# Kernel optimization log

Measured on AMD Instinct MI355X. Metric: run time of the kernel, lower is better.

The kernel has to match this reference:

```python
import math
import jax
import jax.numpy as jnp
from jax import lax
import numpy as np

D_MODEL = 2048
BATCH = 4
SEQ = 2048
DEPTH = 4

GRID_W = 64
CTX_LEN = 256
HEAD_DIM = 128
N_HEADS_TOTAL = D_MODEL // HEAD_DIM
MLA_HEADS = N_HEADS_TOTAL // 2
MLA_NOPE_DIM = 128
MLA_ROPE_DIM = 64
MLA_QK_DIM = MLA_NOPE_DIM + MLA_ROPE_DIM
MLA_V_DIM = HEAD_DIM
MLA_KV_RANK = 512
NA_HEADS = N_HEADS_TOTAL - MLA_HEADS
NA_DIM = HEAD_DIM
NA_KH = 8
NA_KW = 16
EV_IN_WIDTH = MLA_HEADS * MLA_QK_DIM + MLA_KV_RANK + MLA_ROPE_DIM + 3 * NA_HEADS * NA_DIM
ATTN_BLOCK = 128
ROPE_THETA = 10000.0
HGRN_WIDTH = D_MODEL // 2
HGRN_HEADS = HGRN_WIDTH // HEAD_DIM
HGRN_DK = HEAD_DIM
HGRN_DV = HEAD_DIM
HGRN_CHUNK = 64
FORGET_FLOOR = 1e-30
HYENA_WIDTH = D_MODEL - HGRN_WIDTH
HYENA_SHORT = 3
HYENA_EMB = 33
HYENA_BANDS = (HYENA_EMB - 1) // 2
HYENA_FILT_HIDDEN = 64
HYENA_DECAY_TARGET = 1e-2
HYENA_FAST_PCT = 0.3
HYENA_SLOW_PCT = 1.5
OD_IN_WIDTH = 5 * HGRN_WIDTH + 3 * HYENA_WIDTH
MLP_HIDDEN = 4 * D_MODEL
N_EVEN = (DEPTH + 1) // 2
N_ODD = DEPTH // 2
NORM_EPS = 1e-6
NEG_INF = -1e30
F32 = jnp.float32


def rmsnorm(x, g):
    xf = x.astype(F32)
    y = xf * lax.rsqrt(jnp.mean(xf * xf, axis=-1, keepdims=True) + NORM_EPS)
    return (y * g.astype(F32)).astype(x.dtype)


def modulate(x, shift, scale):
    return x * (1.0 + scale) + shift


def rope_1d(x, pos):
    d = x.shape[-1]
    inv_freq = ROPE_THETA ** (-jnp.arange(0, d, 2, dtype=F32) / d)
    ang = pos.astype(F32)[:, None] * inv_freq[None, :]
    cos, sin = jnp.cos(ang)[:, None, :], jnp.sin(ang)[:, None, :]
    x1, x2 = x[..., : d // 2].astype(F32), x[..., d // 2:].astype(F32)
    return jnp.concatenate([x1 * cos - x2 * sin, x2 * cos + x1 * sin], -1).astype(x.dtype)


def rope_2d(x, rows, cols):
    half = x.shape[-1] // 2
    return jnp.concatenate([rope_1d(x[..., :half], rows), rope_1d(x[..., half:], cols)], -1)


def softmax_attend(q, k, v, scale):
    s = jnp.einsum("bhqd,bhkd->bhqk", q, k).astype(F32) * scale
    p = jax.nn.softmax(s, axis=-1).astype(v.dtype)
    return jnp.einsum("bhqk,bhke->bhqe", p, v)


def blocked_attend(q, k, v, scale):
    b, h, n_q, d = q.shape
    n_blk = n_q // ATTN_BLOCK
    qb = q.reshape(b, h, n_blk, ATTN_BLOCK, d).transpose(2, 0, 1, 3, 4)
    ob = lax.map(lambda qi: softmax_attend(qi, k, v, scale), qb)
    return ob.transpose(1, 2, 0, 3, 4).reshape(b, h, n_q, v.shape[-1])


def merge_heads(*outs):
    return jnp.concatenate([o.transpose(0, 2, 1, 3).reshape(o.shape[0], o.shape[2], -1) for o in outs], -1)


def even_heads(p, kv_norm_g, w_ukv, grid_pos):
    b, n, _ = p.shape
    sizes = [MLA_HEADS * MLA_QK_DIM, MLA_KV_RANK, MLA_ROPE_DIM, NA_HEADS * NA_DIM, NA_HEADS * NA_DIM]
    cuts = [int(s) for s in np.cumsum(sizes)]
    q_mla, c_kv, k_pe, q_na, k_na, v_na = jnp.split(p, cuts, axis=-1)
    q = q_mla.reshape(b, n, MLA_HEADS, MLA_QK_DIM)
    q_nope, q_pe = q[..., :MLA_NOPE_DIM], q[..., MLA_NOPE_DIM:]
    k_pe = k_pe[:, :, None, :]
    if grid_pos is not None:
        q_pe = rope_2d(q_pe, *grid_pos)
        k_pe = rope_2d(k_pe, *grid_pos)
    kv = (rmsnorm(c_kv, kv_norm_g) @ w_ukv).reshape(b, n, MLA_HEADS, MLA_NOPE_DIM + MLA_V_DIM)
    k_nope, v = kv[..., :MLA_NOPE_DIM], kv[..., MLA_NOPE_DIM:]
    q = jnp.concatenate([q_nope, q_pe], -1)
    k = jnp.concatenate([k_nope, jnp.broadcast_to(k_pe, (b, n, MLA_HEADS, MLA_ROPE_DIM))], -1)
    bhld = lambda t: t.transpose(0, 2, 1, 3)
    na = lambda t: t.reshape(b, n, NA_HEADS, NA_DIM).transpose(0, 2, 1, 3)
    return bhld(q), bhld(k), bhld(v), na(q_na), na(k_na), na(v_na)


def neighbourhood_attend(q, k, v, k_ctx, v_ctx, rel_bias):
    b, h, n, d = q.shape
    n_rows = n // GRID_W
    kh = min(NA_KH, n_rows)
    r = np.arange(n_rows)
    col = np.arange(GRID_W)
    row_idx = np.clip(r - kh // 2, 0, n_rows - kh)[:, None] + np.arange(kh)[None, :]
    col_start = np.clip(col - NA_KW // 2, 0, GRID_W - NA_KW)
    col_mask = (col[None, :] >= col_start[:, None]) & (col[None, :] < col_start[:, None] + NA_KW)
    row_off = row_idx - r[:, None] + (NA_KH - 1)
    col_off = np.clip(col[None, :] - col[:, None], 1 - NA_KW, NA_KW - 1) + (NA_KW - 1)
    qg = q.reshape(b, h, n_rows, GRID_W, d)
    k_band = k.reshape(b, h, n_rows, GRID_W, d)[:, :, row_idx]
    v_band = v.reshape(b, h, n_rows, GRID_W, d)[:, :, row_idx]
    scale = d ** -0.5
    bias = rel_bias[:, row_off[:, None, :, None], col_off[None, :, None, :]].astype(F32)
    s_nb = jnp.einsum("bhrqd,bhrkwd->bhrqkw", qg, k_band).astype(F32) * scale + bias
    s_nb = jnp.where(col_mask[:, None, :], s_nb, NEG_INF)
    s_ctx = jnp.einsum("bhrqd,bhcd->bhrqc", qg, k_ctx).astype(F32) * scale
    s = jnp.concatenate([s_nb.reshape(b, h, n_rows, GRID_W, kh * GRID_W), s_ctx], -1)
    p = jax.nn.softmax(s, axis=-1).astype(v.dtype)
    p_nb = p[..., : kh * GRID_W].reshape(b, h, n_rows, GRID_W, kh, GRID_W)
    o = (jnp.einsum("bhrqkw,bhrkwd->bhrqd", p_nb, v_band)
         + jnp.einsum("bhrqc,bhcd->bhrqd", p[..., kh * GRID_W:], v_ctx))
    return o.reshape(b, h, n, d)


def even_mixer(a_lat, a_ctx, w_in, kv_norm_g, w_ukv, rel_bias, ctx_out):
    n = a_lat.shape[1]
    pos = jnp.arange(n)
    grid = (pos // GRID_W, pos % GRID_W)
    q_l, k_l, v_l, qn_l, kn_l, vn_l = even_heads(a_lat @ w_in, kv_norm_g, w_ukv, grid)
    q_c, k_c, v_c, qn_c, kn_c, vn_c = even_heads(a_ctx @ w_in, kv_norm_g, w_ukv, None)
    mla_scale = MLA_QK_DIM ** -0.5
    o_mla = blocked_attend(q_l, jnp.concatenate([k_c, k_l], 2), jnp.concatenate([v_c, v_l], 2), mla_scale)
    o_na = neighbourhood_attend(qn_l, kn_l, vn_l, kn_c, vn_c, rel_bias)
    y_lat = merge_heads(o_mla, o_na)
    if not ctx_out:
        return y_lat, None
    y_ctx = merge_heads(softmax_attend(q_c, k_c, v_c, mla_scale),
                        softmax_attend(qn_c, kn_c, vn_c, NA_DIM ** -0.5))
    return y_lat, y_ctx


def gla_chunked(q, v, log_f, s0):
    b, h, n, dk = q.shape
    dv = v.shape[-1]
    n_chunks = n // HGRN_CHUNK
    k = -jnp.expm1(log_f)
    chunks = lambda t: t.reshape(b, h, n_chunks, HGRN_CHUNK, t.shape[-1]).transpose(2, 0, 1, 3, 4)
    causal = jnp.tril(jnp.ones((HGRN_CHUNK, HGRN_CHUNK), dtype=bool))[:, :, None]

    def step(state, inp):
        qc, kc, vc, fc = inp
        cum = jnp.cumsum(fc, axis=2)
        diff = jnp.where(causal, cum[:, :, :, None, :] - cum[:, :, None, :, :], 0.0)
        decay = jnp.where(causal, jnp.exp(diff), 0.0)
        scores = jnp.einsum("bhtd,bhsd,bhtsd->bhts", qc, kc, decay)
        o = (jnp.einsum("bhtd,bhde->bhte", qc * jnp.exp(cum), state)
             + jnp.einsum("bhts,bhse->bhte", scores, vc))
        last = cum[:, :, -1:, :]
        state = (jnp.exp(last[:, :, 0, :])[..., None] * state
                 + jnp.einsum("bhsd,bhse->bhde", kc * jnp.exp(last - cum), vc))
        return state, o

    s_fin, o = lax.scan(step, s0, (chunks(q), chunks(k), chunks(v), chunks(log_f)))
    return o.transpose(1, 2, 0, 3, 4).reshape(b, h, n, dv), s_fin


def log_forget(z, lb):
    f = lb + (1.0 - lb) * jax.nn.sigmoid(z.astype(F32))
    return jnp.log(jnp.maximum(f, FORGET_FLOOR))


def hgrn2_bidir(p_lat, p_ctx, lb_fwd, lb_bwd, norm_g, ctx_out):
    def heads(t):
        b_, n_, _ = t.shape
        return t.astype(F32).reshape(b_, n_, HGRN_HEADS, -1).transpose(0, 2, 1, 3)

    def prep(p):
        q, i, zf, zb, g = jnp.split(p, 5, axis=-1)
        return (heads(jax.nn.silu(q)), heads(i), heads(log_forget(zf, lb_fwd)),
                heads(log_forget(zb, lb_bwd)), g)

    def readout(o, g):
        b_, h_, n_, dv = o.shape
        o = rmsnorm(o, norm_g.reshape(HGRN_HEADS, 1, HGRN_DV)).transpose(0, 2, 1, 3).reshape(b_, n_, h_ * dv)
        return (o * jax.nn.silu(g.astype(F32))).astype(g.dtype)

    rev = lambda t: jnp.flip(t, axis=2)
    q_l, i_l, lff_l, lfb_l, g_l = prep(p_lat)
    q_c, i_c, lff_c, lfb_c, g_c = prep(p_ctx)
    s0 = jnp.zeros((p_ctx.shape[0], HGRN_HEADS, HGRN_DK, HGRN_DV), F32)
    o_cf, s_cf = gla_chunked(q_c, i_c, lff_c, s0)
    o_lf, _ = gla_chunked(q_l, i_l, lff_l, s_cf)
    o_cb, s_cb = gla_chunked(rev(q_c), rev(i_c), rev(lfb_c), s0)
    o_lb, _ = gla_chunked(rev(q_l), rev(i_l), rev(lfb_l), s_cb)
    y_lat = readout(o_lf + rev(o_lb), g_l)
    y_ctx = readout(o_cf + rev(o_cb), g_c) if ctx_out else None
    return y_lat, y_ctx


def short_conv(u, w, bias):
    n = u.shape[1]
    pad = HYENA_SHORT // 2
    up = jnp.pad(u, ((0, 0), (pad, HYENA_SHORT - 1 - pad), (0, 0)))
    out = bias
    for j in range(HYENA_SHORT):
        out = out + up[:, j:j + n] * w[j]
    return out


def hyena_filter(n, w1, b1, w2, b2, w3, b3, freq, w_out):
    pos = jnp.arange(n, dtype=F32)
    t = pos / max(n - 1, 1)
    bands = jnp.linspace(1e-4, HYENA_BANDS - 1, HYENA_BANDS, dtype=F32)
    ang = (2.0 * math.pi / n) * pos[:, None] * bands[None, :]
    z = jnp.concatenate([t[:, None], jnp.cos(ang), -jnp.sin(ang)], -1)
    fr = freq.astype(F32)
    hdn = jnp.sin(fr * (z @ w1.astype(F32) + b1.astype(F32)))
    hdn = jnp.sin(fr * (hdn @ w2.astype(F32) + b2.astype(F32)))
    hdn = jnp.sin(fr * (hdn @ w3.astype(F32) + b3.astype(F32)))
    filt = hdn @ w_out.astype(F32)
# ... rest of the reference not shown
```

## Files before the change

kernel.hip:

```cpp
#include <hip/hip_runtime.h>
#include <stdint.h>
#include <stdio.h>
#include <string.h>

#ifndef MK_MULTI
#define MK_MULTI 0
#endif

constexpr int D = 2048, NB = 4, SEQ = 2048, CTXL = 256, DEPTH = 4;
constexpr int MLAT = NB * SEQ, MCTX = NB * CTXL, MTOT = MLAT + MCTX;
constexpr int EVW = 5184, EVP = 5376, ODW = 8192, HID = 8192;
constexpr int NTHR = 512;
constexpr float NORM_EPS = 1e-6f;

#define XB_TMO      128
#define XB_XCNT(j)  (256  + 64 * (j))
#define XB_XSUB(j)  (1280 + 64 * (j))
#define XB_XGEN(j)  (2304 + 64 * (j))
#define XB_TOP      3328
#define XB_TOPGEN   3392
#define XCD_BAR_WORDS 3456
#define XB_SPIN_CAP (1u << 23)
#define LAS __attribute__((address_space(3)))

// ... 100 lines not shown
constexpr size_t WS_QN    = al256(WS_VM + (size_t)MTOT * 1024 * 2);
constexpr size_t WS_KN    = al256(WS_QN + (size_t)MTOT * 1024 * 2);
constexpr size_t WS_VN    = al256(WS_KN + (size_t)MTOT * 1024 * 2);
constexpr size_t WS_KF    = al256(WS_VN + (size_t)MTOT * 1024 * 2);
constexpr size_t WS_CKV   = al256(WS_KF + (size_t)2 * 1024 * 4096 * 8);
constexpr size_t WS_KPE   = al256(WS_CKV + (size_t)MTOT * 512 * 2);
constexpr size_t WS_HQ    = al256(WS_KPE + (size_t)MTOT * 256 * 2);
constexpr size_t WS_HU    = al256(WS_HQ + (size_t)64 * 36 * 64 * 128 * 2);
constexpr size_t WS_HE    = al256(WS_HU + (size_t)64 * 36 * 128 * 128 * 2);
constexpr size_t WS_SSQ   = al256(WS_HE + (size_t)64 * 36 * 3 * 128 * 4);
constexpr size_t WS_END   = al256(WS_SSQ + (size_t)MTOT * 8 * 4);
static_assert(WS_END <= (size_t)4 * DEPTH * D * 6 * D * 4, "workspace layout exceeds the guaranteed 4 x largest-input size");

constexpr int LDS_BYTES = 152 * 1024;
constexpr int LDS_BARW_OFF = LDS_BYTES - 16;

__device__ __forceinline__ int tid_opaque() { int t = threadIdx.x; asm volatile("" : "+v"(t)); return t; }
__device__ __forceinline__ float silu_f(float x) { return x / (1.0f + __expf(-x)); }
__device__ __forceinline__ float sigmoid_f(float x) { return 1.0f / (1.0f + __expf(-x)); }
__device__ __forceinline__ float wave_sum(float v) {
#pragma unroll
    for (int o = 32; o >= 1; o >>= 1) v += __shfl_xor(v, o);
    return v;
}
__device__ __forceinline__ int mod_row(int r) { return r < MLAT ? (r >> 11) : 4; }
typedef __bf16 bf16x2_v __attribute__((ext_vector_type(2)));
typedef float f32x2_v __attribute__((ext_vector_type(2)));
__device__ __forceinline__ unsigned cvt_pk_bf16(float lo, float hi) { const f32x2_v v = {lo, hi}; const bf16x2_v r = __builtin_convertvector(v, bf16x2_v); return __builtin_bit_cast(unsigned, r); }
__device__ __forceinline__ float bf2f(bf16_t x) { return __uint_as_float((unsigned)x << 16); }
__device__ __forceinline__ float bflo(unsigned w) { return __uint_as_float(w << 16); }
__device__ __forceinline__ float bfhi(unsigned w) { return __uint_as_float(w & 0xffff0000u); }
__device__ __forceinline__ bf16_t f2bf(float f) { return (bf16_t)(cvt_pk_bf16(f, 0.f) & 0xffffu); }

__device__ __forceinline__ void phase_adaln(KP P, float* lds, int l, int cu, int ncu) {
    const int tid = tid_opaque();
    float* sv = lds;
    float* red = lds + 5 * D;
    __syncthreads();
    for (int i = tid; i < 5 * D; i += NTHR) {
        const int r = i / D, k = i % D;
        const float v = r < 4 ? P->c[r * D + k] : P->c_ctx[k];
        sv[i] = silu_f(v);
    }
    __syncthreads();
    const int ng = tid & 15, ks = tid >> 4;
    for (int unit = cu; unit < 192; unit += ncu) {
        const int n0 = unit * 64;
        float acc[5][4];
#pragma unroll
        for (int r = 0; r < 5; ++r)
#pragma unroll
            for (int j = 0; j < 4; ++j) acc[r][j] = 0.f;
        const float* wp = P->ada_w + ((size_t)l * D + ks * 64) * (6 * D) + n0 + ng * 4;
#pragma unroll 16
        for (int k = 0; k < 64; ++k) {
            const float4 w4 = *(const float4*)(wp + (size_t)k * (6 * D));
#pragma unroll
            for (int r = 0; r < 5; ++r) {
                const float s2 = sv[r * D + ks * 64 + k];
                acc[r][0] += s2 * w4.x; acc[r][1] += s2 * w4.y; acc[r][2] += s2 * w4.z; acc[r][3] += s2 * w4.w;
            }
        }
#pragma unroll
        for (int r = 0; r < 5; ++r)
#pragma unroll
            for (int j = 0; j < 4; ++j) red[(ks * 5 + r) * 64 + ng * 4 + j] = acc[r][j];
        __syncthreads();
        if (tid < 320) {
            const int r = tid >> 6, n = tid & 63;
            float s2 = 0.f;
            for (int k2 = 0; k2 < 32; ++k2) s2 += red[(k2 * 5 + r) * 64 + n];
            P->mod[((size_t)l * 5 + r) * (6 * D) + n0 + n] = s2 + P->ada_b[l * 6 * D + n0 + n];
        }
        __syncthreads();
    }
}

__device__ __forceinline__ void phase_prologue(KP P, float* lds) {
    const int tid = tid_opaque(), nb = gridDim.x, bid = blockIdx.x;
    {
        const float4* sx = (const float4*)P->x; float4* dh = (float4*)P->h;
        const size_t n4 = (size_t)MLAT * D / 4;
        for (size_t i = (size_t)bid * NTHR + tid; i < n4; i += (size_t)nb * NTHR) dh[i] = sx[i];
        const float4* sc = (const float4*)P->ctx; float4* dc = (float4*)(P->h + (size_t)MLAT * D);
        const size_t m4 = (size_t)MCTX * D / 4;
        for (size_t i = (size_t)bid * NTHR + tid; i < m4; i += (size_t)nb * NTHR) dc[i] = sc[i];
    }
    if (bid == 0) {
        for (int i = tid; i < 1024; i += NTHR) {
            const int pos = i >> 4, fi = i & 15;
            const float inv = powf(10000.0f, -(float)fi / 16.0f);
            const float ang = (float)pos * inv;
            P->rope[2 * i] = cosf(ang); P->rope[2 * i + 1] = sinf(ang);
        }
    }
    if (bid == 1 % nb) {
        for (int i = tid; i < 2 * 1024; i += NTHR) {
            const int dir = i >> 10, c = i & 1023;
            const float l0 = P->lb_logits[(dir * 2 + 0) * 1024 + c], l1 = P->lb_logits[(dir * 2 + 1) * 1024 + c];
            const float mx = fmaxf(l0, l1), e0 = expf(l0 - mx), e1 = expf(l1 - mx);
            const float p1 = e1 / (e0 + e1);
            P->lb[(dir * 2 + 0) * 1024 + c] = 0.0f;
            P->lb[(dir * 2 + 1) * 1024 + c] = p1;
        }
    }
    phase_adaln(P, lds, 0, bid, nb);
    {
        float* zv = lds;
        float* h1 = lds + 8 * 33;
        float* h2 = h1 + 8 * 64;
        float* h3 = h2 + 8 * 64;
        constexpr int NBL = SEQ / 8, NBC = CTXL / 8, NU = 2 * (NBL + NBC);
        const int pl = tid >> 6, j = tid & 63;
        for (int unit = bid; unit < NU; unit += nb) {
            const int o = unit / (NBL + NBC); const int rem = unit % (NBL + NBC);
            const bool isl = rem < NBL; const int n = isl ? SEQ : CTXL; const int pos0 = (isl ? rem : rem - NBL) * 8;
            __syncthreads();
            if (tid < 8 * 33) {
                const int p2 = tid / 33, i = tid % 33; const int pos = pos0 + p2;
                float v;
                if (i == 0) v = (float)pos / (float)(n - 1);
                else {
                    const int bi = (i - 1) & 15;
                    const float band = 1e-4f + (float)bi * ((15.0f - 1e-4f) / 15.0f);
                    const float ang = (float)(2.0 * 3.14159265358979323846 / (double)n) * (float)pos * band;
                    v = (i <= 16) ? cosf(ang) : -sinf(ang);
                }
                zv[p2 * 33 + i] = v;
            }
            __syncthreads();
            const float fr = P->ffreq[o * 64 + j];
            { float s = P->fb1[o * 64 + j];
              for (int i = 0; i < 33; ++i) s += zv[pl * 33 + i] * P->fw1[(o * 33 + i) * 64 + j];
              h1[pl * 64 + j] = sinf(fr * s); }
            __syncthreads();
            { float s = P->fb2[o * 64 + j];
#pragma unroll 8
              for (int i = 0; i < 64; ++i) s += h1[pl * 64 + i] * P->fw2[(o * 64 + i) * 64 + j];
              h2[pl * 64 + j] = sinf(fr * s); }
// ... 10 lines not shown
                for (int p2 = 0; p2 < 8; ++p2) acc[q][p2] = 0.f;
#pragma unroll 2
            for (int i = 0; i < 64; ++i) {
                float wv[4];
#pragma unroll
                for (int q = 0; q < 4; ++q) wv[q] = P->fwout[(o * 64 + i) * 2048 + tid + q * NTHR];
#pragma unroll
                for (int p2 = 0; p2 < 8; ++p2) { const float hv = h3[p2 * 64 + i];
#pragma unroll
                    for (int q = 0; q < 4; ++q) acc[q][p2] += hv * wv[q]; }
            }
#pragma unroll
            for (int q = 0; q < 4; ++q) {
                const int nn = tid + q * NTHR, dirn = nn >> 10, ch = nn & 1023;
                const float delta = 3.0701134573253944f + (float)ch * ((15.350567286626972f - 3.0701134573253944f) / 1023.0f);
#pragma unroll
                for (int p2 = 0; p2 < 8; ++p2) {
                    const int pos = pos0 + p2; const float t = (float)pos / (float)(n - 1);
                    float* dst = isl ? P->filt_lat + (((size_t)o * 2 + dirn) * SEQ + pos) * 1024 + ch
                                     : P->filt_ctx + (((size_t)o * 2 + dirn) * CTXL + pos) * 1024 + ch;
                    *dst = acc[q][p2] * expf(-t * delta);
                }
            }
        }
    }
}

__device__ __forceinline__ void phase_norm(KP P, int l, int which, int M, bool fold, bool zero_ssq) {
    const int tid = tid_opaque(), lane = tid & 63, w = tid >> 6;
    (void)zero_ssq;
    const float* g = (which == 0 ? P->norm_mix_g : P->norm_mlp_g) + l * D;
    for (int row = blockIdx.x * 8 + w; row < M; row += gridDim.x * 8) {
        float* hr = P->h + (size_t)row * D;
        float4 v[8]; float ss = 0.f;
#pragma unroll
        for (int i = 0; i < 8; ++i) v[i] = *(const float4*)(hr + i * 256 + lane * 4);
        if (fold && row >= MLAT) {
            const float* sl = P->kv + (size_t)(row - MLAT) * D;
#pragma unroll
            for (int ks = 0; ks < 8; ++ks)
#pragma unroll
                for (int i = 0; i < 8; ++i) { const float4 a = *(const float4*)(sl + (size_t)ks * MCTX * D + i * 256 + lane * 4); v[i].x += a.x; v[i].y += a.y; v[i].z += a.z; v[i].w += a.w; }
#pragma unroll
            for (int i = 0; i < 8; ++i) *(float4*)(hr + i * 256 + lane * 4) = v[i];
        }
#pragma unroll
        for (int i = 0; i < 8; ++i) ss += v[i].x * v[i].x + v[i].y * v[i].y + v[i].z * v[i].z + v[i].w * v[i].w;
        ss = wave_sum(ss);
        const float rstd = rsqrtf(ss * (1.0f / D) + NORM_EPS);
        const float* mr = P->mod + ((size_t)l * 5 + mod_row(row)) * (6 * D) + (which == 0 ? 0 : 3 * D);
        bf16_t* ar = P->a + (size_t)row * D;
#pragma unroll
        for (int i = 0; i < 8; ++i) {
            const int col = i * 256 + lane * 4;
            const float4 gg = *(const float4*)(g + col), sh = *(const float4*)(mr + col), sc = *(const float4*)(mr + D + col);
            float4 o;
            o.x = v[i].x * rstd * gg.x * (1.0f + sc.x) + sh.x;
            o.y = v[i].y * rstd * gg.y * (1.0f + sc.y) + sh.y;
            o.z = v[i].z * rstd * gg.z * (1.0f + sc.z) + sh.z;
            o.w = v[i].w * rstd * gg.w * (1.0f + sc.w) + sh.w;
            uint2 pk; pk.x = cvt_pk_bf16(o.x, o.y); pk.y = cvt_pk_bf16(o.z, o.w);
            *(uint2*)(ar + col) = pk;
        }
    }
}

namespace pg8 {
#define PG8_LAS __attribute__((address_space(3)))
typedef short bf16x8 __attribute__((ext_vector_type(8)));
// ... 116 lines not shown
    PG8_WAIT_V(0);
    if (wr == 0) PG8_BAR;
    PG8_BAR;
#undef PG8_SA
#undef PG8_SB
#undef PG8_STAGE
#undef PG8_LDA
#undef PG8_LDB
#undef PG8_MMA
#undef PG8_WAIT_V
#undef PG8_WAIT_L
#undef PG8_BAR
#undef PG8_SCHED
}
}

struct EpiStoreF32 {
    static constexpr bool PERM = false;
    float* C; int ldc;
    __device__ __forceinline__ void operator()(const pg8::f32x4 (&acc)[2][2][4][2], const pg8::Unit& u, int wr, int wc, int fr, int fq) const {
        const int row0 = u.pm * 256 + wr * 64 + fr, col0 = u.pn * 256 + wc * 32 + 4 * fq;
#pragma unroll
        for (int ai = 0; ai < 2; ++ai)
#pragma unroll
            for (int m = 0; m < 4; ++m) { float* rowp = C + (size_t)(row0 + ai * 128 + m * 16) * ldc + col0;
#pragma unroll
                for (int bj = 0; bj < 2; ++bj)
#pragma unroll
                    for (int n = 0; n < 2; ++n) *(pg8::f32x4*)(rowp + bj * 128 + n * 16) = acc[ai][bj][m][n]; }
    }
};
struct EpiResid {
    static constexpr bool PERM = false;
    float* h; const float* gate; float* slab;
    __device__ __forceinline__ void operator()(const pg8::f32x4 (&acc)[2][2][4][2], const pg8::Unit& u, int wr, int wc, int fr, int fq) const {
        const int row0 = u.pm * 256 + wr * 64 + fr, col0 = u.pn * 256 + wc * 32 + 4 * fq;
#pragma unroll
        for (int ai = 0; ai < 2; ++ai)
#pragma unroll
            for (int m = 0; m < 4; ++m) { const int row = row0 + ai * 128 + m * 16; float* rowp = h + (size_t)row * D + col0; const float* gp = gate + (size_t)mod_row(row) * (6 * D) + col0;
#pragma unroll
                for (int bj = 0; bj < 2; ++bj)
#pragma unroll
                    for (int n = 0; n < 2; ++n) { const pg8::f32x4 gt = *(const pg8::f32x4*)(gp + bj * 128 + n * 16); const pg8::f32x4 v = gt * acc[ai][bj][m][n]; float* q = rowp + bj * 128 + n * 16;
                        if (u.atomic) { *(pg8::f32x4*)(slab + ((size_t)(u.k0 / u.nk) * MCTX + (row - MLAT)) * D + col0 + bj * 128 + n * 16) = v; }
                        else { const pg8::f32x4 hv = *(const pg8::f32x4*)q; *(pg8::f32x4*)q = hv + v; } } }
    }
};
struct EpiRelu2Bf16 {
    static constexpr bool PERM = true;
    bf16_t* O; int ldc;
    __device__ __forceinline__ void operator()(const pg8::f32x4 (&acc)[2][2][4][2], const pg8::Unit& u, int wr, int wc, int fr, int fq) const {
        const int row0 = u.pm * 256 + wr * 64 + fr, col0 = u.pn * 256 + wc * 32 + 8 * fq;
#pragma unroll
        for (int ai = 0; ai < 2; ++ai)
#pragma unroll
            for (int m = 0; m < 4; ++m) { bf16_t* rowp = O + (size_t)(row0 + ai * 128 + m * 16) * ldc + col0;
#pragma unroll
                for (int bj = 0; bj < 2; ++bj) { pg8::f32x4 v0 = acc[ai][bj][m][0], v1 = acc[ai][bj][m][1];
#pragma unroll
                    for (int j = 0; j < 4; ++j) { const float a0 = fmaxf(v0[j], 0.f), a1 = fmaxf(v1[j], 0.f); v0[j] = a0 * a0; v1[j] = a1 * a1; }
                    pg8::u32x4 w; w.x = cvt_pk_bf16(v0[0], v0[1]); w.y = cvt_pk_bf16(v0[2], v0[3]); w.z = cvt_pk_bf16(v1[0], v1[1]); w.w = cvt_pk_bf16(v1[2], v1[3]);
                    *(pg8::u32x4*)(rowp + bj * 128) = w; } }
    }
};
template <class F> __device__ __forceinline__ void epi_bf16_rows(const pg8::f32x4 (&acc)[2][2][4][2], int row0, const F& dst) {
#pragma unroll
    for (int ai = 0; ai < 2; ++ai)
#pragma unroll
        for (int m = 0; m < 4; ++m) { const int row = row0 + ai * 128 + m * 16;
#pragma unroll
            for (int bj = 0; bj < 2; ++bj) { const pg8::f32x4 v0 = acc[ai][bj][m][0], v1 = acc[ai][bj][m][1];
                pg8::u32x4 w; w.x = cvt_pk_bf16(v0[0], v0[1]); w.y = cvt_pk_bf16(v0[2], v0[3]); w.z = cvt_pk_bf16(v1[0], v1[1]); w.w = cvt_pk_bf16(v1[2], v1[3]);
                *(pg8::u32x4*)dst(row, bj) = w; } }
}
struct EpiStoreBf16 {
    static constexpr bool PERM = true;
    bf16_t* O; int ldc;
    __device__ __forceinline__ void operator()(const pg8::f32x4 (&acc)[2][2][4][2], const pg8::Unit& u, int wr, int wc, int fr, int fq) const {
// ... 33 lines not shown
#pragma unroll
        for (int ai = 0; ai < 2; ++ai)
#pragma unroll
            for (int m = 0; m < 4; ++m) { const int row = row0 + ai * 128 + m * 16; const pg8::f32x4 sa = *(const pg8::f32x4*)(ssq + (size_t)row * 8), sb = *(const pg8::f32x4*)(ssq + (size_t)row * 8 + 4);
                const float rs = rsqrtf((((sa[0] + sa[1]) + (sa[2] + sa[3])) + ((sb[0] + sb[1]) + (sb[2] + sb[3]))) * (1.0f / 512.0f) + NORM_EPS);
#pragma unroll
                for (int bj = 0; bj < 2; ++bj) { const pg8::f32x4 v0 = acc[ai][bj][m][0] * rs, v1 = acc[ai][bj][m][1] * rs;
                    pg8::u32x4 w; w.x = cvt_pk_bf16(v0[0], v0[1]); w.y = cvt_pk_bf16(v0[2], v0[3]); w.z = cvt_pk_bf16(v1[0], v1[1]); w.w = cvt_pk_bf16(v1[2], v1[3]);
                    *(pg8::u32x4*)(bj == 0 ? kb + (size_t)row * 1536 : vb + (size_t)row * 1024) = w; } }
    }
};
template <class Epi> __device__ __forceinline__ void run_gemm(LAS unsigned char* lds, const bf16_t* A, const bf16_t* Bt, int M, int N, int K, const Epi& E) {
    pg8::Gemm g{A, Bt, M, N, K}; pg8::StaticOrder S; S.init(M, N, K, (int)gridDim.x, (int)blockIdx.x);
    pg8::gemm_phase<Epi, pg8::StaticOrder>(lds, g, S, E);
}
template <class Epi> __device__ __forceinline__ void run_gemm_split(LAS unsigned char* lds, const bf16_t* A, const bf16_t* Bt, int M, int N, int K, const Epi& E) {
    pg8::Gemm g{A, Bt, M, N, K}; pg8::SplitOrder S; S.init(M, N, K, (int)gridDim.x, (int)blockIdx.x);
    pg8::gemm_phase<Epi, pg8::SplitOrder>(lds, g, S, E);
}

struct WtTile { const float* W; bf16_t* Wt; const float* rs; int K, N, k0, n0, ns; };
__device__ __forceinline__ WtTile wt_tile(KP P, int unit) {
    WtTile r; int t; r.rs = nullptr;
    if (unit < 1344)      { const int j = unit / 672;          t = unit % 672;           r.W = P->ev_w_in + (size_t)j * D * EVW; r.Wt = P->wt_ev + (size_t)j * EVP * D; r.K = D; r.N = EVW; }
    else if (unit < 3392) { const int j = (unit - 1344) / 1024; t = (unit - 1344) % 1024; r.W = P->od_w_in + (size_t)j * D * ODW; r.Wt = P->wt_od + (size_t)j * ODW * D; r.K = D; r.N = ODW; }
    else if (unit < 3520) { const int j = (unit - 3392) / 64;   t = (unit - 3392) % 64;   r.W = P->w_ukv + (size_t)j * 512 * D;   r.Wt = P->wt_ukv + (size_t)j * D * 512;  r.K = 512; r.N = D; r.rs = P->kv_norm_g + j * 512; }
    else if (unit < 4544) { const int j = (unit - 3520) / 256;  t = (unit - 3520) % 256;  r.W = P->w_out + (size_t)j * D * D;     r.Wt = P->wt_out + (size_t)j * D * D;    r.K = D; r.N = D; }
    else if (unit < 8640) { const int j = (unit - 4544) / 1024; t = (unit - 4544) % 1024; r.W = P->mlp_w1 + (size_t)j * D * HID;  r.Wt = P->wt_w1 + (size_t)j * HID * D;   r.K = D; r.N = HID; }
    else                  { const int j = (unit - 8640) / 1024; t = (unit - 8640) % 1024; r.W = P->mlp_w2 + (size_t)j * HID * D;  r.Wt = P->wt_w2 + (size_t)j * D * HID;   r.K = HID; r.N = D; }
    const int nkt = r.K / 256; r.k0 = (t % nkt) * 256; r.n0 = (t / nkt) * 64;
    r.ns = r.n0; if (unit < 1344) r.ns = r.n0 < 2048 ? r.n0 : (r.n0 < 5120 ? r.n0 + 64 : (r.n0 < 5184 ? r.n0 - 5120 + 2048 : r.N));
    return r;
}
template <int MODE> __device__ __forceinline__ void phase_convert_weights(KP P, float* ldsf, int cu, int ncu) {
    unsigned* T = (unsigned*)ldsf;
    const int tid = tid_opaque();
    constexpr int NTILES = MODE == 0 ? 12736 - 1280 : (MODE == 1 ? 256 : 1024);
#define WT_MAP(j_) (MODE == 0 ? ((j_) < 4032 ? (j_) : ((j_) < 4032 + 2304 ? (j_) + 256 : (j_) + 1280)) : (MODE == 1 ? 4032 + (j_) : 6592 + (j_)))
    float4 r0[4], r1[4];
#define WT_LOAD(u_) do { const WtTile q_ = wt_tile(P, WT_MAP(u_)); _Pragma("unroll") for (int i = 0; i < 4; ++i) { const int idx = tid + i * NTHR, c4 = idx & 15, kp = idx >> 4; \
        if (q_.ns + c4 * 4 < q_.N) { const float* src = q_.W + (size_t)(q_.k0 + 2 * kp) * q_.N + q_.ns + c4 * 4; r0[i] = *(const float4*)src; r1[i] = *(const float4*)(src + q_.N); \
            if (q_.rs) { const float g0_ = q_.rs[q_.k0 + 2 * kp], g1_ = q_.rs[q_.k0 + 2 * kp + 1]; r0[i].x *= g0_; r0[i].y *= g0_; r0[i].z *= g0_; r0[i].w *= g0_; r1[i].x *= g1_; r1[i].y *= g1_; r1[i].z *= g1_; r1[i].w *= g1_; } } \
        else { r0[i] = make_float4(0.f, 0.f, 0.f, 0.f); r1[i] = r0[i]; } } } while (0)
    int unit = cu;
    if (unit < NTILES) WT_LOAD(unit);
    for (; unit < NTILES; unit += ncu) {
        __syncthreads();
#pragma unroll
        for (int i = 0; i < 4; ++i) {
            const int idx = tid + i * NTHR, c4 = idx & 15, kp = idx >> 4;
            T[(c4 * 4 + 0) * 129 + kp] = cvt_pk_bf16(r0[i].x, r1[i].x);
            T[(c4 * 4 + 1) * 129 + kp] = cvt_pk_bf16(r0[i].y, r1[i].y);
            T[(c4 * 4 + 2) * 129 + kp] = cvt_pk_bf16(r0[i].z, r1[i].z);
            T[(c4 * 4 + 3) * 129 + kp] = cvt_pk_bf16(r0[i].w, r1[i].w);
        }
        if (unit + ncu < NTILES) WT_LOAD(unit + ncu);
        __syncthreads();
        const WtTile q = wt_tile(P, WT_MAP(unit));
#pragma unroll
        for (int i = 0; i < 4; ++i) {
            const int idx = tid + i * NTHR, kc = idx & 31, n = idx >> 5;
            uint4 w; w.x = T[n * 129 + kc * 4 + 0]; w.y = T[n * 129 + kc * 4 + 1]; w.z = T[n * 129 + kc * 4 + 2]; w.w = T[n * 129 + kc * 4 + 3];
            *(uint4*)(q.Wt + (size_t)(q.n0 + n) * q.K + q.k0 + kc * 8) = w;
        }
    }
#undef WT_LOAD
#undef WT_MAP
    __syncthreads();
}

__device__ __forceinline__ void phase_ckvnorm(KP P, int e) {
    const int tid = tid_opaque(), lane = tid & 63, w = tid >> 6;
    const float* g = P->kv_norm_g + e * 512;
    for (int row = blockIdx.x * 8 + w; row < MTOT; row += gridDim.x * 8) {
        const uint4 x = *(const uint4*)(P->ckv + (size_t)row * 512 + lane * 8);
        float v[8] = {bflo(x.x), bfhi(x.x), bflo(x.y), bfhi(x.y), bflo(x.z), bfhi(x.z), bflo(x.w), bfhi(x.w)};
        float ss = 0.f;
#pragma unroll
        for (int j = 0; j < 8; ++j) ss += v[j] * v[j];
        ss = wave_sum(ss);
        const float rstd = rsqrtf(ss * (1.0f / 512.0f) + NORM_EPS);
        const float4 g0 = *(const float4*)(g + lane * 8), g1 = *(const float4*)(g + lane * 8 + 4);
        uint4 o; o.x = cvt_pk_bf16(v[0] * rstd * g0.x, v[1] * rstd * g0.y); o.y = cvt_pk_bf16(v[2] * rstd * g0.z, v[3] * rstd * g0.w);
        o.z = cvt_pk_bf16(v[4] * rstd * g1.x, v[5] * rstd * g1.y); o.w = cvt_pk_bf16(v[6] * rstd * g1.z, v[7] * rstd * g1.w);
        *(uint4*)(P->ckvn + (size_t)row * 512 + lane * 8) = o;
    }
}
__device__ __forceinline__ void rope_pair(const bf16_t* src, int dd, int pos, const float* rope, bool lat, uint4& oa, uint4& ob) {
    const uint4 xa = *(const uint4*)(src + dd), xb = *(const uint4*)(src + dd + 16);
    if (!lat) { oa = xa; ob = xb; return; }
    const float a[8] = {bflo(xa.x), bfhi(xa.x), bflo(xa.y), bfhi(xa.y), bflo(xa.z), bfhi(xa.z), bflo(xa.w), bfhi(xa.w)};
    const float b[8] = {bflo(xb.x), bfhi(xb.x), bflo(xb.y), bfhi(xb.y), bflo(xb.z), bfhi(xb.z), bflo(xb.w), bfhi(xb.w)};
    float ra[8], rb[8]; const int i0 = dd & 15;
#pragma unroll
    for (int j = 0; j < 8; ++j) { const float cs = rope[(pos * 16 + i0 + j) * 2], sn = rope[(pos * 16 + i0 + j) * 2 + 1]; ra[j] = a[j] * cs - b[j] * sn; rb[j] = b[j] * cs + a[j] * sn; }
    oa.x = cvt_pk_bf16(ra[0], ra[1]); oa.y = cvt_pk_bf16(ra[2], ra[3]); oa.z = cvt_pk_bf16(ra[4], ra[5]); oa.w = cvt_pk_bf16(ra[6], ra[7]);
    ob.x = cvt_pk_bf16(rb[0], rb[1]); ob.y = cvt_pk_bf16(rb[2], rb[3]); ob.z = cvt_pk_bf16(rb[4], rb[5]); ob.w = cvt_pk_bf16(rb[6], rb[7]);
}
__device__ __forceinline__ void phase_rope_fix(KP P) {
    const size_t total = (size_t)MTOT * 36;
    for (size_t it = (size_t)blockIdx.x * NTHR + tid_opaque(); it < total; it += (size_t)gridDim.x * NTHR) {
// ... 562 lines not shown
#pragma unroll
        for (int i = 0; i < 8; ++i) { v[i] = *(const float4*)(hr + i * 256 + lane * 4); ss += v[i].x * v[i].x + v[i].y * v[i].y + v[i].z * v[i].z + v[i].w * v[i].w; }
        ss = wave_sum(ss);
        const float rstd = rsqrtf(ss * (1.0f / D) + NORM_EPS);
        float* orow = P->out + (size_t)row * D;
#pragma unroll
        for (int i = 0; i < 8; ++i) {
            const int col = i * 256 + lane * 4;
            const float4 gg = *(const float4*)(P->final_norm_g + col);
            *(float4*)(orow + col) = make_float4(v[i].x * rstd * gg.x, v[i].y * rstd * gg.y, v[i].z * rstd * gg.z, v[i].w * rstd * gg.w);
        }
    }
}

__global__ void __launch_bounds__(NTHR, 2) mega(Params Pk) {
    extern __shared__ __attribute__((aligned(16))) unsigned char lds_raw[];
    float* lds = (float*)lds_raw;
    volatile LAS unsigned* barw = (volatile LAS unsigned*)((LAS unsigned char*)lds_raw + LDS_BARW_OFF);
    if (threadIdx.x < 4) barw[threadIdx.x] = 0u;
    __syncthreads();
    XcdBarrier bar; bar.bar = Pk.bar; bar.x = 0; bar.st = barw;
    const int lo = Pk.ph_lo, hi = Pk.ph_hi;
    if (hi - lo > 1) bar = xcd_barrier_post(Pk.bar, barw);
    int ph = 0;
#ifndef ONLY_SITE
#define ONLY_SITE -1
#endif
#ifndef DUP_SITE
#define DUP_SITE -1
#endif
#define PHASE(id, body) do { if (ONLY_SITE < 0 || ONLY_SITE == (id)) { if (ph >= lo && ph < hi) { KP P = kargs(); int reps_ = 1; if (DUP_SITE == (id)) { reps_ = 2; asm volatile("" : "+s"(reps_)); } for (int rep_ = 0; rep_ < reps_; ++rep_) { body; if (rep_ + 1 < reps_) __syncthreads(); } if (ph + 1 < hi) xcd_barrier(bar); } } ++ph; } while (0)

    LAS unsigned char* ldsl = (LAS unsigned char*)lds_raw;
    PHASE(0, (phase_prologue(P, lds), phase_convert_weights<0>(P, lds, (int)blockIdx.x, (int)gridDim.x)));
    for (int l = 0; l < DEPTH; ++l) {
        const bool ctx_out = l < DEPTH - 1;
        const int Mo = ctx_out ? MTOT : MLAT;
        PHASE(1, (phase_norm(P, l, 0, MTOT, l > 0, (l & 1) == 0), (l == 0 ? phase_filter_fft(P, (char*)lds_raw) : (void)0)));
        if ((l & 1) == 0) {
            const int e = l >> 1;
            PHASE(2, (run_gemm(ldsl, P->a, P->wt_ev + (size_t)e * EVP * D, MTOT, EVP, D, EpiEvenRoute{P->qm, P->ckv, P->qn, P->kn, P->vn, P->kpe, P->ssq})));
            PHASE(4, (phase_rope_fix(P), run_gemm(ldsl, P->ckv, P->wt_ukv + (size_t)e * D * 512, MTOT, D, 512, EpiKV{P->km, P->vm, P->ssq})));
            PHASE(5, phase_attn_mfma(P, e, (char*)lds_raw));
        } else {
            const int o = l >> 1;
            PHASE(6, (run_gemm(ldsl, P->a, P->wt_od + (size_t)o * ODW * D, MTOT, ODW, D, EpiStoreBf16{P->p, ODW}),
                      ((l == 1 && gridDim.x == 256 && blockIdx.x >= 128) ? phase_convert_weights<2>(P, lds, (int)blockIdx.x - 128, 128) : (void)0),
                      ((l == 1 && gridDim.x != 256) ? phase_convert_weights<2>(P, lds, (int)blockIdx.x, (int)gridDim.x) : (void)0)));
            PHASE(7, (phase_hgrn_pre(P, o, (char*)lds_raw), phase_hyena_prep(P, o, MTOT)));
            PHASE(16, (phase_hgrn_seq(P, (char*)lds_raw), phase_hyena_fft(P, o, (char*)lds_raw), phase_hyena_conv(P, o, false, ctx_out, lds)));
            PHASE(8, phase_hgrn_readout(P, o, Mo));
        }
        PHASE(9, (run_gemm_split(ldsl, P->y, P->wt_out + (size_t)l * D * D, Mo, D, D, EpiResid{P->h, P->mod + (size_t)l * 5 * 6 * D + 2 * D, P->kv})));
        PHASE(10, phase_norm(P, l, 1, Mo, ctx_out, false));
        PHASE(11, (run_gemm(ldsl, P->a, P->wt_w1 + (size_t)l * HID * D, Mo, HID, D, EpiRelu2Bf16{P->u, HID}),
                   ((l < DEPTH - 1 && gridDim.x == 256 && blockIdx.x >= 128) ? phase_adaln(P, lds, l + 1, (int)blockIdx.x - 128, 128) : (void)0),
                   ((l < DEPTH - 1 && gridDim.x != 256) ? phase_adaln(P, lds, l + 1, (int)blockIdx.x, (int)gridDim.x) : (void)0),
                   ((l == 1 && gridDim.x == 256 && blockIdx.x >= 128) ? phase_convert_weights<1>(P, lds, (int)blockIdx.x - 128, 128) : (void)0),
                   ((l == 1 && gridDim.x != 256) ? phase_convert_weights<1>(P, lds, (int)blockIdx.x, (int)gridDim.x) : (void)0)));
        PHASE(12, (run_gemm_split(ldsl, P->u, P->wt_w2 + (size_t)l * D * HID, Mo, D, HID, EpiResid{P->h, P->mod + (size_t)l * 5 * 6 * D + 5 * D, P->kv})));
    }
    PHASE(13, phase_final(P));
#undef PHASE
}

constexpr int N_PHASES = 1 + 2 * (1 + 3 + 4) + 2 * (1 + 4 + 4) + 1;

extern "C" void kernel_launch(void* const* d_in, const int* in_sizes, int n_in, void* d_out, int out_size, void* d_ws, size_t ws_size, hipStream_t stream) {
    static int grid = 0;
    if (grid == 0) {
        if (n_in != 30 || out_size != MLAT * D || ws_size < WS_END) {
            fprintf(stderr, "kernel_launch: unexpected sizes n_in %d out %d ws %zu (need %zu)\n", n_in, out_size, ws_size, (size_t)WS_END); grid = -1; return;
        }
        int dev = 0, cus = 0, per_cu = 0;
        if (hipGetDevice(&dev) != hipSuccess || hipDeviceGetAttribute(&cus, hipDeviceAttributeMultiprocessorCount, dev) != hipSuccess) { grid = -1; return; }
        if (hipFuncSetAttribute((const void*)mega, hipFuncAttributeMaxDynamicSharedMemorySize, LDS_BYTES) != hipSuccess) { fprintf(stderr, "kernel_launch: hipFuncSetAttribute failed\n"); grid = -1; return; }
        if (hipOccupancyMaxActiveBlocksPerMultiprocessor(&per_cu, (const void*)mega, NTHR, LDS_BYTES) != hipSuccess || per_cu < 1)
            fprintf(stderr, "kernel_launch: occupancy query reports %d blocks per CU\n", per_cu);
        (void)hipGetLastError();
        grid = cus;
    }
    if (grid < 0) return;
    (void)hipMemsetAsync((char*)d_ws + WS_BAR, 0, XCD_BAR_WORDS * 4, stream);
    Params P; memset(&P, 0, sizeof(P));
    const float** ip = (const float**)&P;
    for (int i = 0; i < 30; ++i) ip[i] = (const float*)d_in[i];
    P.out = (float*)d_out;
    char* ws = (char*)d_ws;
    P.bar = (unsigned*)(ws + WS_BAR);
    P.mod = (float*)(ws + WS_MOD); P.lb = (float*)(ws + WS_LB); P.rope = (float*)(ws + WS_ROPE);
    P.h = (float*)(ws + WS_H); P.a = (bf16_t*)(ws + WS_A); P.p = (bf16_t*)(ws + WS_P); P.kv = (float*)(ws + WS_KV);
    P.ckvn = (bf16_t*)(ws + WS_CKVN); P.y = (bf16_t*)(ws + WS_Y); P.u = (bf16_t*)(ws + WS_U); P.filt_lat = (float*)(ws + WS_FLAT); P.filt_ctx = (float*)(ws + WS_FCTX);
    P.zb = (float*)(ws + WS_ZB); P.x0b = (float*)(ws + WS_X0B); P.of = (float*)(ws + WS_OF); P.ob = (float*)(ws + WS_OB);
// ... 18 lines not shown
```

Before: 5.735 ms.

## Hoist all adaLN and weight conversion into prologue, drop input copy

Computes the adaLN modulation for every layer and converts all weight tiles to bf16 in the prologue phase. Previously this work was spread across later GEMM phases on the upper half of the blocks. It also removes the prologue copy of x and ctx into the hidden buffer. Instead, the layer-0 norm and the residual epilogue read directly from the inputs through a new input pointer. This trades overlapped background work for a longer but simpler prologue, and it saves one full pass over the activations.

Measured after the change: 5.607 ms. 1.02x faster.

```diff
diff --git a/kernel.hip b/kernel.hip
--- a/kernel.hip
+++ b/kernel.hip
@@ -156,60 +156,8 @@
 __device__ __forceinline__ float bfhi(unsigned w) { return __uint_as_float(w & 0xffff0000u); }
 __device__ __forceinline__ bf16_t f2bf(float f) { return (bf16_t)(cvt_pk_bf16(f, 0.f) & 0xffffu); }
 
-__device__ __forceinline__ void phase_adaln(KP P, float* lds, int l, int cu, int ncu) {
-    const int tid = tid_opaque();
-    float* sv = lds;
-    float* red = lds + 5 * D;
-    __syncthreads();
-    for (int i = tid; i < 5 * D; i += NTHR) {
-        const int r = i / D, k = i % D;
-        const float v = r < 4 ? P->c[r * D + k] : P->c_ctx[k];
-        sv[i] = silu_f(v);
-    }
-    __syncthreads();
-    const int ng = tid & 15, ks = tid >> 4;
-    for (int unit = cu; unit < 192; unit += ncu) {
-        const int n0 = unit * 64;
-        float acc[5][4];
-#pragma unroll
-        for (int r = 0; r < 5; ++r)
-#pragma unroll
-            for (int j = 0; j < 4; ++j) acc[r][j] = 0.f;
-        const float* wp = P->ada_w + ((size_t)l * D + ks * 64) * (6 * D) + n0 + ng * 4;
-#pragma unroll 16
-        for (int k = 0; k < 64; ++k) {
-            const float4 w4 = *(const float4*)(wp + (size_t)k * (6 * D));
-#pragma unroll
-            for (int r = 0; r < 5; ++r) {
-                const float s2 = sv[r * D + ks * 64 + k];
-                acc[r][0] += s2 * w4.x; acc[r][1] += s2 * w4.y; acc[r][2] += s2 * w4.z; acc[r][3] += s2 * w4.w;
-            }
-        }
-#pragma unroll
-        for (int r = 0; r < 5; ++r)
-#pragma unroll
-            for (int j = 0; j < 4; ++j) red[(ks * 5 + r) * 64 + ng * 4 + j] = acc[r][j];
-        __syncthreads();
-        if (tid < 320) {
-            const int r = tid >> 6, n = tid & 63;
-            float s2 = 0.f;
-            for (int k2 = 0; k2 < 32; ++k2) s2 += red[(k2 * 5 + r) * 64 + n];
-            P->mod[((size_t)l * 5 + r) * (6 * D) + n0 + n] = s2 + P->ada_b[l * 6 * D + n0 + n];
-        }
-        __syncthreads();
-    }
-}
-
 __device__ __forceinline__ void phase_prologue(KP P, float* lds) {
     const int tid = tid_opaque(), nb = gridDim.x, bid = blockIdx.x;
-    {
-        const float4* sx = (const float4*)P->x; float4* dh = (float4*)P->h;
-        const size_t n4 = (size_t)MLAT * D / 4;
-        for (size_t i = (size_t)bid * NTHR + tid; i < n4; i += (size_t)nb * NTHR) dh[i] = sx[i];
-        const float4* sc = (const float4*)P->ctx; float4* dc = (float4*)(P->h + (size_t)MLAT * D);
-        const size_t m4 = (size_t)MCTX * D / 4;
-        for (size_t i = (size_t)bid * NTHR + tid; i < m4; i += (size_t)nb * NTHR) dc[i] = sc[i];
-    }
     if (bid == 0) {
         for (int i = tid; i < 1024; i += NTHR) {
             const int pos = i >> 4, fi = i & 15;
@@ -228,7 +176,47 @@
             P->lb[(dir * 2 + 1) * 1024 + c] = p1;
         }
     }
-    phase_adaln(P, lds, 0, bid, nb);
+    {
+        float* sv = lds;
+        float* red = lds + 5 * D;
+        for (int i = tid; i < 5 * D; i += NTHR) {
+            const int r = i / D, k = i % D;
+            const float v = r < 4 ? P->c[r * D + k] : P->c_ctx[k];
+            sv[i] = silu_f(v);
+        }
+        __syncthreads();
+        const int ng = tid & 15, ks = tid >> 4;
+        for (int unit = bid; unit < DEPTH * 192; unit += nb) {
+            const int l = unit / 192, n0 = (unit % 192) * 64;
+            float acc[5][4];
+#pragma unroll
+            for (int r = 0; r < 5; ++r)
+#pragma unroll
+                for (int j = 0; j < 4; ++j) acc[r][j] = 0.f;
+            const float* wp = P->ada_w + ((size_t)l * D + ks * 64) * (6 * D) + n0 + ng * 4;
+#pragma unroll 16
+            for (int k = 0; k < 64; ++k) {
+                const float4 w4 = *(const float4*)(wp + (size_t)k * (6 * D));
+#pragma unroll
+                for (int r = 0; r < 5; ++r) {
+                    const float s = sv[r * D + ks * 64 + k];
+                    acc[r][0] += s * w4.x; acc[r][1] += s * w4.y; acc[r][2] += s * w4.z; acc[r][3] += s * w4.w;
+                }
+            }
+#pragma unroll
+            for (int r = 0; r < 5; ++r)
+#pragma unroll
+                for (int j = 0; j < 4; ++j) red[(ks * 5 + r) * 64 + ng * 4 + j] = acc[r][j];
+            __syncthreads();
+            if (tid < 320) {
+                const int r = tid >> 6, n = tid & 63;
+                float s = 0.f;
+                for (int k2 = 0; k2 < 32; ++k2) s += red[(k2 * 5 + r) * 64 + n];
+                P->mod[((size_t)l * 5 + r) * (6 * D) + n0 + n] = s + P->ada_b[l * 6 * D + n0 + n];
+            }
+            __syncthreads();
+        }
+    }
     {
         float* zv = lds;
         float* h1 = lds + 8 * 33;
@@ -305,9 +293,10 @@
     const float* g = (which == 0 ? P->norm_mix_g : P->norm_mlp_g) + l * D;
     for (int row = blockIdx.x * 8 + w; row < M; row += gridDim.x * 8) {
         float* hr = P->h + (size_t)row * D;
+        const float* hs = (l == 0 && (which == 0 || row >= MLAT)) ? (row < MLAT ? P->x + (size_t)row * D : P->ctx + (size_t)(row - MLAT) * D) : hr;
         float4 v[8]; float ss = 0.f;
 #pragma unroll
-        for (int i = 0; i < 8; ++i) v[i] = *(const float4*)(hr + i * 256 + lane * 4);
+        for (int i = 0; i < 8; ++i) v[i] = *(const float4*)(hs + i * 256 + lane * 4);
         if (fold && row >= MLAT) {
             const float* sl = P->kv + (size_t)(row - MLAT) * D;
 #pragma unroll
@@ -490,7 +479,7 @@
 };
 struct EpiResid {
     static constexpr bool PERM = false;
-    float* h; const float* gate; float* slab;
+    float* h; const float* gate; float* slab; const float* hin;
     __device__ __forceinline__ void operator()(const pg8::f32x4 (&acc)[2][2][4][2], const pg8::Unit& u, int wr, int wc, int fr, int fq) const {
         const int row0 = u.pm * 256 + wr * 64 + fr, col0 = u.pn * 256 + wc * 32 + 4 * fq;
 #pragma unroll
@@ -502,7 +491,7 @@
 #pragma unroll
                     for (int n = 0; n < 2; ++n) { const pg8::f32x4 gt = *(const pg8::f32x4*)(gp + bj * 128 + n * 16); const pg8::f32x4 v = gt * acc[ai][bj][m][n]; float* q = rowp + bj * 128 + n * 16;
                         if (u.atomic) { *(pg8::f32x4*)(slab + ((size_t)(u.k0 / u.nk) * MCTX + (row - MLAT)) * D + col0 + bj * 128 + n * 16) = v; }
-                        else { const pg8::f32x4 hv = *(const pg8::f32x4*)q; *(pg8::f32x4*)q = hv + v; } } }
+                        else { const pg8::f32x4 hv = *(const pg8::f32x4*)(hin + (size_t)row * D + col0 + bj * 128 + n * 16); *(pg8::f32x4*)q = hv + v; } } }
     }
 };
 struct EpiRelu2Bf16 {
@@ -602,19 +591,18 @@
     r.ns = r.n0; if (unit < 1344) r.ns = r.n0 < 2048 ? r.n0 : (r.n0 < 5120 ? r.n0 + 64 : (r.n0 < 5184 ? r.n0 - 5120 + 2048 : r.N));
     return r;
 }
-template <int MODE> __device__ __forceinline__ void phase_convert_weights(KP P, float* ldsf, int cu, int ncu) {
+__device__ __forceinline__ void phase_convert_weights(KP P, float* ldsf) {
     unsigned* T = (unsigned*)ldsf;
     const int tid = tid_opaque();
-    constexpr int NTILES = MODE == 0 ? 12736 - 1280 : (MODE == 1 ? 256 : 1024);
-#define WT_MAP(j_) (MODE == 0 ? ((j_) < 4032 ? (j_) : ((j_) < 4032 + 2304 ? (j_) + 256 : (j_) + 1280)) : (MODE == 1 ? 4032 + (j_) : 6592 + (j_)))
+    constexpr int NTILES = 12736;
     float4 r0[4], r1[4];
-#define WT_LOAD(u_) do { const WtTile q_ = wt_tile(P, WT_MAP(u_)); _Pragma("unroll") for (int i = 0; i < 4; ++i) { const int idx = tid + i * NTHR, c4 = idx & 15, kp = idx >> 4; \
+#define WT_LOAD(u_) do { const WtTile q_ = wt_tile(P, (u_)); _Pragma("unroll") for (int i = 0; i < 4; ++i) { const int idx = tid + i * NTHR, c4 = idx & 15, kp = idx >> 4; \
         if (q_.ns + c4 * 4 < q_.N) { const float* src = q_.W + (size_t)(q_.k0 + 2 * kp) * q_.N + q_.ns + c4 * 4; r0[i] = *(const float4*)src; r1[i] = *(const float4*)(src + q_.N); \
             if (q_.rs) { const float g0_ = q_.rs[q_.k0 + 2 * kp], g1_ = q_.rs[q_.k0 + 2 * kp + 1]; r0[i].x *= g0_; r0[i].y *= g0_; r0[i].z *= g0_; r0[i].w *= g0_; r1[i].x *= g1_; r1[i].y *= g1_; r1[i].z *= g1_; r1[i].w *= g1_; } } \
         else { r0[i] = make_float4(0.f, 0.f, 0.f, 0.f); r1[i] = r0[i]; } } } while (0)
-    int unit = cu;
+    int unit = blockIdx.x;
     if (unit < NTILES) WT_LOAD(unit);
-    for (; unit < NTILES; unit += ncu) {
+    for (; unit < NTILES; unit += gridDim.x) {
         __syncthreads();
 #pragma unroll
         for (int i = 0; i < 4; ++i) {
@@ -624,9 +612,9 @@
             T[(c4 * 4 + 2) * 129 + kp] = cvt_pk_bf16(r0[i].z, r1[i].z);
             T[(c4 * 4 + 3) * 129 + kp] = cvt_pk_bf16(r0[i].w, r1[i].w);
         }
-        if (unit + ncu < NTILES) WT_LOAD(unit + ncu);
-        __syncthreads();
-        const WtTile q = wt_tile(P, WT_MAP(unit));
+        if (unit + (int)gridDim.x < NTILES) WT_LOAD(unit + (int)gridDim.x);
+        __syncthreads();
+        const WtTile q = wt_tile(P, unit);
 #pragma unroll
         for (int i = 0; i < 4; ++i) {
             const int idx = tid + i * NTHR, kc = idx & 31, n = idx >> 5;
@@ -635,8 +623,6 @@
         }
     }
 #undef WT_LOAD
-#undef WT_MAP
-    __syncthreads();
 }
 
 __device__ __forceinline__ void phase_ckvnorm(KP P, int e) {
@@ -1265,7 +1251,7 @@
 #define PHASE(id, body) do { if (ONLY_SITE < 0 || ONLY_SITE == (id)) { if (ph >= lo && ph < hi) { KP P = kargs(); int reps_ = 1; if (DUP_SITE == (id)) { reps_ = 2; asm volatile("" : "+s"(reps_)); } for (int rep_ = 0; rep_ < reps_; ++rep_) { body; if (rep_ + 1 < reps_) __syncthreads(); } if (ph + 1 < hi) xcd_barrier(bar); } } ++ph; } while (0)
 
     LAS unsigned char* ldsl = (LAS unsigned char*)lds_raw;
-    PHASE(0, (phase_prologue(P, lds), phase_convert_weights<0>(P, lds, (int)blockIdx.x, (int)gridDim.x)));
+    PHASE(0, (phase_prologue(P, lds), phase_convert_weights(P, lds)));
     for (int l = 0; l < DEPTH; ++l) {
         const bool ctx_out = l < DEPTH - 1;
         const int Mo = ctx_out ? MTOT : MLAT;
@@ -1277,21 +1263,15 @@
             PHASE(5, phase_attn_mfma(P, e, (char*)lds_raw));
         } else {
             const int o = l >> 1;
-            PHASE(6, (run_gemm(ldsl, P->a, P->wt_od + (size_t)o * ODW * D, MTOT, ODW, D, EpiStoreBf16{P->p, ODW}),
-                      ((l == 1 && gridDim.x == 256 && blockIdx.x >= 128) ? phase_convert_weights<2>(P, lds, (int)blockIdx.x - 128, 128) : (void)0),
-                      ((l == 1 && gridDim.x != 256) ? phase_convert_weights<2>(P, lds, (int)blockIdx.x, (int)gridDim.x) : (void)0)));
+            PHASE(6, (run_gemm(ldsl, P->a, P->wt_od + (size_t)o * ODW * D, MTOT, ODW, D, EpiStoreBf16{P->p, ODW})));
             PHASE(7, (phase_hgrn_pre(P, o, (char*)lds_raw), phase_hyena_prep(P, o, MTOT)));
             PHASE(16, (phase_hgrn_seq(P, (char*)lds_raw), phase_hyena_fft(P, o, (char*)lds_raw), phase_hyena_conv(P, o, false, ctx_out, lds)));
             PHASE(8, phase_hgrn_readout(P, o, Mo));
         }
-        PHASE(9, (run_gemm_split(ldsl, P->y, P->wt_out + (size_t)l * D * D, Mo, D, D, EpiResid{P->h, P->mod + (size_t)l * 5 * 6 * D + 2 * D, P->kv})));
+        PHASE(9, (run_gemm_split(ldsl, P->y, P->wt_out + (size_t)l * D * D, Mo, D, D, EpiResid{P->h, P->mod + (size_t)l * 5 * 6 * D + 2 * D, P->kv, (l == 0 ? P->x : (const float*)P->h)})));
         PHASE(10, phase_norm(P, l, 1, Mo, ctx_out, false));
-        PHASE(11, (run_gemm(ldsl, P->a, P->wt_w1 + (size_t)l * HID * D, Mo, HID, D, EpiRelu2Bf16{P->u, HID}),
-                   ((l < DEPTH - 1 && gridDim.x == 256 && blockIdx.x >= 128) ? phase_adaln(P, lds, l + 1, (int)blockIdx.x - 128, 128) : (void)0),
-                   ((l < DEPTH - 1 && gridDim.x != 256) ? phase_adaln(P, lds, l + 1, (int)blockIdx.x, (int)gridDim.x) : (void)0),
-                   ((l == 1 && gridDim.x == 256 && blockIdx.x >= 128) ? phase_convert_weights<1>(P, lds, (int)blockIdx.x - 128, 128) : (void)0),
-                   ((l == 1 && gridDim.x != 256) ? phase_convert_weights<1>(P, lds, (int)blockIdx.x, (int)gridDim.x) : (void)0)));
-        PHASE(12, (run_gemm_split(ldsl, P->u, P->wt_w2 + (size_t)l * D * HID, Mo, D, HID, EpiResid{P->h, P->mod + (size_t)l * 5 * 6 * D + 5 * D, P->kv})));
+        PHASE(11, (run_gemm(ldsl, P->a, P->wt_w1 + (size_t)l * HID * D, Mo, HID, D, EpiRelu2Bf16{P->u, HID})));
+        PHASE(12, (run_gemm_split(ldsl, P->u, P->wt_w2 + (size_t)l * D * HID, Mo, D, HID, EpiResid{P->h, P->mod + (size_t)l * 5 * 6 * D + 5 * D, P->kv, (const float*)P->h})));
     }
     PHASE(13, phase_final(P));
 #undef PHASE
```
